# Kernel optimization log

Hardware: AMD Instinct MI355X
Metric: run time of the kernel (lower is better)

## Reference

```python
import math
import jax
import jax.numpy as jnp
from jax import lax
import numpy as np


D_MODEL = 1024
BATCH = 8
SEQ = 2048
DEPTH = 4

RMS_EPS = 1e-6
LN_EPS = 1e-5
NEG_INF = -1e30

NSA_HEADS = 8
NSA_KV_HEADS = 2
NSA_GROUP = NSA_HEADS // NSA_KV_HEADS
HEAD_DIM = 64
CMP_BLOCK = 32
CMP_STRIDE = 16
CMP_HIDDEN = 256
SEL_BLOCK = 64
SEL_TOPK = 16
WINDOW = 512
Q_BLOCK = 64
FORCE_BONUS = 1e4

SSM_HEADS = 8
SSM_HEAD_DIM = 64
SSM_D_INNER = SSM_HEADS * SSM_HEAD_DIM
SSM_GROUPS = 2
SSM_STATE = 128
SSM_CONV = 4
SSM_CHUNK = 128
SSM_BC_DIM = SSM_GROUPS * SSM_STATE
SSM_CONV_DIM = SSM_D_INNER + 2 * SSM_BC_DIM

GMLP_WIDTH = 2 * D_MODEL
GMLP_GROUPS = 8
GMLP_GROUP_DIM = GMLP_WIDTH // GMLP_GROUPS
GMLP_CHUNK = 128

FFN_HIDDEN = -(-8 * D_MODEL // (3 * 256)) * 256

NSA_Q_DIM = NSA_HEADS * HEAD_DIM
NSA_KV_DIM = NSA_KV_HEADS * HEAD_DIM
NSA_GATE_DIM = 3 * NSA_HEADS
EVEN_SPLITS = (NSA_Q_DIM,) + (NSA_KV_DIM,) * 6 + (NSA_GATE_DIM, SSM_D_INNER, SSM_CONV_DIM, SSM_HEADS)
EVEN_SPLIT_POINTS = [int(v) for v in np.cumsum(EVEN_SPLITS)[:-1]]
EVEN_IN_DIM = int(sum(EVEN_SPLITS))
EVEN_MIX_DIM = NSA_Q_DIM + SSM_D_INNER


def rms_norm(x, w):
    xf = x.astype(jnp.float32)
    y = xf * lax.rsqrt(jnp.mean(jnp.square(xf), axis=-1, keepdims=True) + RMS_EPS)
    return (y * w.astype(jnp.float32)).astype(x.dtype)


def layer_norm(x, w, b):
    xf = x.astype(jnp.float32)
    mu = jnp.mean(xf, axis=-1, keepdims=True)
    var = jnp.mean(jnp.square(xf - mu), axis=-1, keepdims=True)
    y = (xf - mu) * lax.rsqrt(var + LN_EPS) * w.astype(jnp.float32) + b.astype(jnp.float32)
    return y.astype(x.dtype)


def masked_softmax(scores, mask):
    p = jax.nn.softmax(jnp.where(mask, scores, NEG_INF), axis=-1)
    return jnp.where(mask, p, 0.0)


def alibi_slopes(n):
    return (2.0 ** (-8.0 * np.arange(1, n + 1) / n)).astype(np.float32)


def compress_blocks(kv, pe, w1, w2):
    s = kv.shape[2]
    n_cmp = (s - CMP_BLOCK) // CMP_STRIDE + 1
    idx = np.arange(n_cmp)[:, None] * CMP_STRIDE + np.arange(CMP_BLOCK)[None, :]
    blocks = kv[:, :, idx] + pe
    blocks = blocks.reshape(blocks.shape[:3] + (CMP_BLOCK * HEAD_DIM,))
    return jax.nn.silu(blocks @ w1) @ w2


def selection_overlap(n_cmp, n_sel):
    cs = np.arange(n_cmp)[:, None] * CMP_STRIDE
    ss = np.arange(n_sel)[None, :] * SEL_BLOCK
    ov = np.minimum(cs + CMP_BLOCK, ss + SEL_BLOCK) - np.maximum(cs, ss)
    return (np.clip(ov, 0, None) / CMP_BLOCK).astype(np.float32)


def nsa_attention(q, kc, vc, ks, vs, kw, vw, gate_logits, cmp_pe, cmp_w1, cmp_w2):
    b, s = q.shape[0], q.shape[1]
    dtype = q.dtype
    f32 = jnp.float32
    g, r, hd = NSA_KV_HEADS, NSA_GROUP, HEAD_DIM
    qg = (q * (hd ** -0.5)).transpose(0, 2, 1, 3).reshape(b, g, r, s, hd)
    kc, vc, ks, vs, kw, vw = [t.transpose(0, 2, 1, 3) for t in (kc, vc, ks, vs, kw, vw)]
    slopes = jnp.asarray(alibi_slopes(NSA_HEADS).reshape(g, r))[:, :, None, None]
    pos = np.arange(s)

    kcb = compress_blocks(kc, cmp_pe[0], cmp_w1[0], cmp_w2[0])
    vcb = compress_blocks(vc, cmp_pe[1], cmp_w1[1], cmp_w2[1])
    n_cmp = kcb.shape[2]
    cmp_end = np.arange(n_cmp) * CMP_STRIDE + CMP_BLOCK - 1
    d_cmp = (pos[:, None] - cmp_end[None, :]).astype(np.float32)
    s_cmp = jnp.einsum('bgrtd,bgcd->bgrtc', qg, kcb).astype(f32) - slopes * d_cmp
    p_cmp = masked_softmax(s_cmp, d_cmp >= 0)
    o_cmp = jnp.einsum('bgrtc,bgcd->bgrtd', p_cmp.astype(dtype), vcb)

    n_sel = s // SEL_BLOCK
    top_k = min(SEL_TOPK, n_sel)
    imp = jnp.einsum('bgrtc,cj->bgtj', p_cmp, jnp.asarray(selection_overlap(n_cmp, n_sel)))
    blk = np.arange(n_sel)[None, :]
    cur = (pos // SEL_BLOCK)[:, None]
    forced = ((blk == 0) | (blk == cur) | (blk == cur - 1)).astype(np.float32) * FORCE_BONUS
    eligible = blk * SEL_BLOCK <= pos[:, None]
    imp = jnp.where(eligible, imp + forced, -1.0)
    _, sel_idx = lax.top_k(imp, top_k)

    nqb = s // Q_BLOCK
    q_blocks = qg.reshape(b, g, r, nqb, Q_BLOCK, hd).transpose(3, 0, 1, 2, 4, 5)
    idx_blocks = sel_idx.reshape(b, g, nqb, Q_BLOCK, top_k).transpose(2, 0, 1, 3, 4)
    ks_blk = ks.reshape(b, g, n_sel, SEL_BLOCK, hd)
    vs_blk = vs.reshape(b, g, n_sel, SEL_BLOCK, hd)
    pad = ((0, 0), (0, 0), (WINDOW, 0), (0, 0))
    kw_pad = jnp.pad(kw, pad)
    vw_pad = jnp.pad(vw, pad)
    gather_blocks = jax.vmap(jax.vmap(lambda kv, ix: kv[ix]))
    n_key_sel = top_k * SEL_BLOCK
    n_key_win = Q_BLOCK + WINDOW

    def query_block(args):
        qi, q_blk, ix = args
        start = qi * Q_BLOCK
        t = start + jnp.arange(Q_BLOCK)
        k_sel = gather_blocks(ks_blk, ix).reshape(b, g, Q_BLOCK, n_key_sel, hd)
        v_sel = gather_blocks(vs_blk, ix).reshape(b, g, Q_BLOCK, n_key_sel, hd)
        s_pos = (ix[..., None] * SEL_BLOCK + jnp.arange(SEL_BLOCK)).reshape(b, g, Q_BLOCK, n_key_sel)
        d_sel = (t[:, None] - s_pos)[:, :, None]
        s_sel = jnp.einsum('bgrqd,bgqkd->bgrqk', q_blk, k_sel).astype(f32) - slopes * d_sel.astype(f32)
        o_sel = jnp.einsum('bgrqk,bgqkd->bgrqd', masked_softmax(s_sel, d_sel >= 0).astype(dtype), v_sel)
        k_win = lax.dynamic_slice_in_dim(kw_pad, start, n_key_win, axis=2)
        v_win = lax.dynamic_slice_in_dim(vw_pad, start, n_key_win, axis=2)
        w_pos = start - WINDOW + jnp.arange(n_key_win)
        d_win = t[:, None] - w_pos[None, :]
        s_win = jnp.einsum('bgrqd,bgkd->bgrqk', q_blk, k_win).astype(f32) - slopes * d_win.astype(f32)
        win_mask = (d_win >= 0) & (d_win < WINDOW) & (w_pos >= 0)[None, :]
        o_win = jnp.einsum('bgrqk,bgkd->bgrqd', masked_softmax(s_win, win_mask).astype(dtype), v_win)
        return o_sel, o_win

    o_sel, o_win = lax.map(query_block, (jnp.arange(nqb), q_blocks, idx_blocks))
    o_sel = o_sel.transpose(1, 2, 3, 0, 4, 5).reshape(b, g, r, s, hd)
    o_win = o_win.transpose(1, 2, 3, 0, 4, 5).reshape(b, g, r, s, hd)

    gates = jax.nn.sigmoid(gate_logits.astype(f32)).astype(dtype).transpose(0, 2, 1, 3).reshape(b, g, r, s, 3)
    out = gates[..., 0:1] * o_cmp + gates[..., 1:2] * o_sel + gates[..., 2:3] * o_win
    return out.reshape(b, NSA_HEADS, s, hd).transpose(0, 2, 1, 3).reshape(b, s, NSA_HEADS * hd)


def causal_depthwise_conv(x, w, bias):
    ch = x.shape[-1]
    y = lax.conv_general_dilated(x, w[:, None, :].astype(x.dtype), window_strides=(1,),
                                 padding=[(SSM_CONV - 1, 0)], dimension_numbers=('NWC', 'WIO', 'NWC'),
                                 feature_group_count=ch)
    return y + bias.astype(x.dtype)


def ssd_chunked(x, a, bm, cm):
    b, s, h, p = x.shape
    g, n = bm.shape[2], bm.shape[3]
    r = h // g
    c, l = s // SSM_CHUNK, SSM_CHUNK
    x = x.reshape(b, c, l, g, r, p)
    bm = bm.reshape(b, c, l, g, n)
    cm = cm.reshape(b, c, l, g, n)
    a_cs = jnp.cumsum(a.reshape(b, c, l, g, r).transpose(0, 3, 4, 1, 2), axis=-1)
    causal = np.tril(np.ones((l, l), dtype=bool))
    decay_in = jnp.exp(jnp.where(causal, a_cs[..., :, None] - a_cs[..., None, :], -jnp.inf))
    cb = jnp.einsum('bclgn,bcsgn->bgcls', cm, bm)
    y_diag = jnp.einsum('bgrcls,bcsgrp->bclgrp', cb[:, :, None] * decay_in, x)
    decay_states = jnp.exp(a_cs[..., -1:] - a_cs)
    states = jnp.einsum('bcsgn,bgrcs,bcsgrp->bcgrpn', bm, decay_states, x)
    chunk_decay = jnp.exp(a_cs[..., -1])

    def step(carry, inp):
        st, dec = inp
        return carry * dec[..., None, None] + st, carry

    init = jnp.zeros((b, g, r, p, n), jnp.float32)
    _, prev = lax.scan(step, init, (states.transpose(1, 0, 2, 3, 4, 5), chunk_decay.transpose(3, 0, 1, 2)))
    prev = prev.transpose(1, 0, 2, 3, 4, 5)
    y_off = jnp.einsum('bclgn,bcgrpn,bgrcl->bclgrp', cm, prev, jnp.exp(a_cs))
    return (y_diag + y_off).reshape(b, s, h, p)


def mamba2_mixer(z, xbc, dt, conv_w, conv_b, dt_bias, a_log, d_skip, norm_w):
    b, s = z.shape[0], z.shape[1]
    dtype = z.dtype
    f32 = jnp.float32
    xbc = jax.nn.silu(causal_depthwise_conv(xbc, conv_w, conv_b))
    xs, bm, cm = jnp.split(xbc, [SSM_D_INNER, SSM_D_INNER + SSM_BC_DIM], axis=-1)
    xs = xs.reshape(b, s, SSM_HEADS, SSM_HEAD_DIM).astype(f32)
    bm = bm.reshape(b, s, SSM_GROUPS, SSM_STATE).astype(f32)
    cm = cm.reshape(b, s, SSM_GROUPS, SSM_STATE).astype(f32)
    dt = jax.nn.softplus(dt.astype(f32) + dt_bias.astype(f32))
    a = -jnp.exp(a_log.astype(f32))
    y = ssd_chunked(xs * dt[..., None], dt * a, bm, cm)
    y = y + xs * d_skip.astype(f32)[:, None]
    gsz = SSM_D_INNER // SSM_GROUPS
    y = y.reshape(b, s, SSM_GROUPS, gsz) * jax.nn.silu(z.astype(f32)).reshape(b, s, SSM_GROUPS, gsz)
    y = rms_norm(y, norm_w.reshape(SSM_GROUPS, gsz))
    return y.reshape(b, s, SSM_D_INNER).astype(dtype)


def attn_ssm_mixer(h, w_in, w_out, cmp_pe, cmp_w1, cmp_w2, conv_w, conv_b, dt_bias, a_log, d_skip, norm_w):
    b, s = h.shape[0], h.shape[1]
    q, kc, vc, ks, vs, kw, vw, gl, z, xbc, dt = jnp.split(h @ w_in, EVEN_SPLIT_POINTS, axis=-1)
    kv = [t.reshape(b, s, NSA_KV_HEADS, HEAD_DIM) for t in (kc, vc, ks, vs, kw, vw)]
    o_attn = nsa_attention(q.reshape(b, s, NSA_HEADS, HEAD_DIM), kv[0], kv[1], kv[2], kv[3], kv[4], kv[5],
                           gl.reshape(b, s, NSA_HEADS, 3), cmp_pe, cmp_w1, cmp_w2)
    o_ssm = mamba2_mixer(z, xbc, dt, conv_w, conv_b, dt_bias, a_log, d_skip, norm_w)
    return jnp.concatenate([o_attn, o_ssm], axis=-1) @ w_out


def chunked_gmlp(h, w_in, ln_w, ln_b, w_s, b_s, w_out):
    b, s = h.shape[0], h.shape[1]
    u, v = jnp.split(jax.nn.gelu(h @ w_in, approximate=False), 2, axis=-1)
    v = layer_norm(v, ln_w, ln_b).reshape(b, s // GMLP_CHUNK, GMLP_CHUNK, GMLP_GROUPS, GMLP_GROUP_DIM)
    causal = np.tril(np.ones((GMLP_CHUNK, GMLP_CHUNK), dtype=bool))
# ... rest of the reference not shown
```

## Files before the change

kernel.hip:

```cpp
#include <hip/hip_runtime.h>
#include <cstdio>
#include <cstdint>

namespace pg8 {
#define PG8_LAS __attribute__((address_space(3)))
typedef unsigned short bf16_t;
typedef short bf16x8 __attribute__((ext_vector_type(8)));
typedef float f32x4 __attribute__((ext_vector_type(4)));
typedef unsigned u32x4 __attribute__((ext_vector_type(4)));
typedef float f32x2 __attribute__((ext_vector_type(2)));
constexpr int BM = 256, BK = 64, HALF = 128, HTB = HALF * BK * 2  , STAGE_BYTES = 8 * HTB, NXCD = 8, WGM = 8;

__host__ __device__ __forceinline__ int lds_byte(int r, int c) { const int st = (r >> 4) * 2 + (c >> 5), rr = r & 15, cc = c & 31, ob = rr * 64 + cc * 2; return st * 1024 + (ob ^ (((ob >> 9) & 1) << 5)); }
__host__ __device__ __forceinline__ void stage_rc(int b, int& R, int& C) { const int st = b / 1024, sb = b % 1024, swz = sb ^ (((sb >> 9) & 1) << 5); R = (st >> 1) * 16 + swz / 64; C = (st & 1) * 32 + (swz % 64) / 2; }
__host__ __device__ __forceinline__ int perm32(int rho) { const int n = rho >> 4, i = rho & 15; return 8 * (i >> 2) + 4 * n + (i & 3); }

struct Unit { int pm, pn; };
struct Gemm { const bf16_t* A; const bf16_t* Bt; int M, N, K, lda; };

struct StaticOrder {
    int nM, nN, nwg, G, c;
    __host__ __device__ void init(int M, int N, int G_, int c_) { nM = M / BM; nN = N / BM; nwg = nM * nN; G = G_; c = c_; }
    __host__ __device__ bool next(int i, Unit& u) const {
        const long L = (long)i * G + c; if (L >= nwg) return false;
// ... 217 lines not shown
            PG8_BAR; PG8_WAIT_L(0); PG8_MMA(0, 1, At, B1); PG8_BAR;
            PG8_LDA(At, 1, 1); PG8_STAGE(PG8_SA(1, 0), a3, voffA);
            PG8_BAR; PG8_WAIT_L(0); PG8_MMA(1, 0, At, B0); PG8_BAR; PG8_SCHED;
            PG8_STAGE(PG8_SB(1, 1), b3 + hstepB, voffB);
            PG8_WAIT_V(6); PG8_BAR; PG8_MMA(1, 1, At, B1); PG8_BAR;
            }
        }
        if constexpr (ALIGN_EPI) { if (wr == 0) PG8_BAR; }
        if constexpr (!Epi::AFTER_DRAIN) { E(acc, cur, wr, wc, fr, fq); S.done(cur); }
        if (!has_next) break;
#pragma unroll
        for (int a = 0; a < 2; ++a)
#pragma unroll
            for (int b = 0; b < 2; ++b)
#pragma unroll
                for (int m = 0; m < 4; ++m)
#pragma unroll
                    for (int n = 0; n < 2; ++n) acc[a][b][m][n] = (f32x4){0.f, 0.f, 0.f, 0.f};
        cur = nxt; cA = nA; cB = nB; ++ui;
        if constexpr (ALIGN_EPI) { if (wr == 1) PG8_BAR; }
    }
    PG8_WAIT_V(0);
    if constexpr (!ALIGN_EPI) { if (wr == 0) PG8_BAR; }
    PG8_BAR;
    if constexpr (Epi::AFTER_DRAIN) { E.fused(acc, cur, wr, wc, fr, fq, lds, wid, lane); S.done(cur); }
#undef PG8_SA
#undef PG8_SB
#undef PG8_STAGE
#undef PG8_LDA
#undef PG8_LDB
#undef PG8_MMA
#undef PG8_WAIT_V
#undef PG8_WAIT_L
#undef PG8_BAR
#undef PG8_SCHED
}
}

constexpr int NWAVES = 8;
constexpr int BATCH = 8, SEQ = 2048, D = 1024, M = BATCH * SEQ, FFH = 2816, DEPTH = 4;
constexpr int EV_IN = 2848, EV_IN_PAD = 3072;
constexpr float RMS_EPS = 1e-6f, LN_EPS = 1e-5f;

constexpr size_t MiB = 1u << 20;
constexpr size_t WS_CTL = 0, CTL_ZERO_BYTES = 64 * 1024;
constexpr size_t WS_SMALL = 1 * MiB;
constexpr size_t WS_WFFN = 2 * MiB, WFFN_STRIDE = 17301504;
constexpr size_t WS_WEV = 68 * MiB, WEV_STRIDE = 10 * MiB;
constexpr size_t WS_WOD = 88 * MiB, WOD_STRIDE = 12 * MiB;
constexpr size_t WS_A = 112 * MiB;
constexpr size_t WS_BIG = 144 * MiB;
constexpr size_t WS_Q = WS_BIG, WS_KV = WS_BIG + 16 * MiB, WS_Z = WS_BIG + 40 * MiB, WS_XBC = WS_BIG + 56 * MiB, WS_GLDT = WS_BIG + 88 * MiB, WS_YD = WS_BIG + 90 * MiB  ,
                 WS_SST = WS_BIG + 106 * MiB  , WS_CCONV = WS_BIG + 122 * MiB  , WS_H1 = WS_BIG + 130 * MiB, WS_KCB = WS_BIG + 132 * MiB, WS_YEV = WS_BIG;
constexpr size_t WS_ACSG = WS_SMALL + 64 * 1024  , WS_ATOT = WS_SMALL + 640 * 1024  ;
constexpr size_t WS_T = WS_BIG, WS_YFF = WS_BIG + 88 * MiB;
constexpr size_t WS_U = WS_BIG, WS_V = WS_BIG + 64 * MiB, WS_ST = WS_BIG + 128 * MiB, WS_YOD = WS_BIG + 64 * MiB;
constexpr size_t WS_END = 280 * MiB;
constexpr int CW_BAR = 4096;

constexpr int SCR_BYTES = 152 * 1024;
constexpr int MISC_OFF = SCR_BYTES;
constexpr int LDS_BYTES = SCR_BYTES + 512;

#define GAS __attribute__((address_space(1)))
#define LAS __attribute__((address_space(3)))
typedef unsigned short bf16;
typedef unsigned v4u __attribute__((ext_vector_type(4)));
typedef unsigned v2u __attribute__((ext_vector_type(2)));
typedef float f32x4 __attribute__((ext_vector_type(4)));
typedef float f32x2 __attribute__((ext_vector_type(2)));
typedef GAS unsigned gu32;
#define RLX_AGENT __ATOMIC_RELAXED, __HIP_MEMORY_SCOPE_AGENT
#define LDS_WAIT() asm volatile("s_waitcnt lgkmcnt(0)" ::: "memory")
#define VM_WAIT() asm volatile("s_waitcnt vmcnt(0)" ::: "memory")
__device__ __forceinline__ unsigned f2bf(float f) { unsigned u = __builtin_bit_cast(unsigned, f); return (u + 0x7fffu + ((u >> 16) & 1u)) >> 16; }
__device__ __forceinline__ unsigned pk2(float lo, float hi) { return f2bf(lo) | (f2bf(hi) << 16); }
__device__ __forceinline__ float bflo(unsigned w) { return __builtin_bit_cast(float, w << 16); }
__device__ __forceinline__ float bfhi(unsigned w) { return __builtin_bit_cast(float, w & 0xffff0000u); }
__device__ __forceinline__ float bf2f(bf16 h) { return __builtin_bit_cast(float, (unsigned)h << 16); }
__device__ __forceinline__ float wave_sum(float v) {
#pragma unroll
    for (int o = 1; o < 64; o <<= 1) v += __shfl_xor(v, o);
    return v;
}
__device__ __forceinline__ float wave_max(float v) {
#pragma unroll
    for (int o = 1; o < 64; o <<= 1) v = fmaxf(v, __shfl_xor(v, o));
    return v;
}
__device__ __forceinline__ float silu_f(float x) { return x / (1.0f + __expf(-x)); }
__device__ __forceinline__ float sigmoid_f(float x) { return 1.0f / (1.0f + __expf(-x)); }

__device__ __forceinline__ int flane() { return (int)__builtin_amdgcn_mbcnt_hi(~0u, __builtin_amdgcn_mbcnt_lo(~0u, 0u)); }
#define XB_TMO      128
#define XB_XCNT(j)  (256  + 64 * (j))
#define XB_XSUB(j)  (1280 + 64 * (j))
#define XB_XGEN(j)  (2304 + 64 * (j))
#define XB_TOP      3328
#define XB_TOPGEN   3392
#define XCD_BAR_WORDS 3456
#define XB_SPIN_CAP (1u << 22)

__device__ __forceinline__ unsigned xb_ld(unsigned* p)              { return __hip_atomic_load(p, __ATOMIC_RELAXED, __HIP_MEMORY_SCOPE_AGENT); }
__device__ __forceinline__ unsigned xb_add(unsigned* p, unsigned v) { return __hip_atomic_fetch_add(p, v, __ATOMIC_RELAXED, __HIP_MEMORY_SCOPE_AGENT); }
__device__ __forceinline__ unsigned xb_xcc_id() { return (unsigned)__builtin_amdgcn_s_getreg((3 << 11) | 20) & 0xFu; }
#define XB_SPIN(cond, bar) do { unsigned _sp = 0; while (cond) { __builtin_amdgcn_s_sleep(1); \
// ... 36 lines not shown
            if (og + 1u == (tg + 1u) * nx) xb_add(&bar[XB_TOPGEN], 1u);
            else XB_SPIN(xb_ld(&bar[XB_TOPGEN]) == tg, bar);
            __builtin_amdgcn_fence(__ATOMIC_ACQUIRE, "agent");
            xb_add(&bar[XB_XGEN(b.x)], 1u);
            asm volatile("s_waitcnt vmcnt(0)" ::: "memory");
        } else {
            XB_SPIN(xb_ld(&bar[XB_XGEN(b.x)]) == gen, bar);
            __builtin_amdgcn_fence(__ATOMIC_ACQUIRE, "agent");
            asm volatile("s_waitcnt vmcnt(0)" ::: "memory");
        }
    }
    __syncthreads();
}

struct Frame {
    LAS unsigned char* lds;
    unsigned char* ws;
    int tid, lane, wave, G, bid;
    float* out;
};

enum InIdx { I_X = 0, I_GAINS, I_WG, I_WU, I_WD, I_EVIN, I_EVOUT, I_PE, I_CW1, I_CW2, I_CONVW, I_CONVB, I_DTB, I_ALOG, I_DSKIP, I_SNORM, I_ODIN, I_LNW, I_LNB, I_WS, I_BS, I_ODOUT };

__device__ __forceinline__ const float* inp(const Frame& F, int i) {
    volatile LAS unsigned* t = (volatile LAS unsigned*)(F.lds + MISC_OFF) + 32 + 2 * i;
    const unsigned lo = __builtin_amdgcn_readfirstlane(t[0]), hi = __builtin_amdgcn_readfirstlane(t[1]);
    return (const float*)(((unsigned long long)hi << 32) | lo);
}
struct TJob { const float* W; int K, N; bf16* dst; int mode; const float* gain; int gain_lo; int row_off; };
__device__ __forceinline__ int evin_row(int n) {
    if (n < 1280) return n;
    if (n < 1304) return 2816 + (n - 1280);
    if (n < 1816) return 1280 + (n - 1304);
    if (n < 2840) return 1792 + (n - 1816);
    return 2840 + (n - 2840);
}
__device__ __forceinline__ void transpose_item(const TJob& J, int local, LAS float* scr, int lane) {
    const int nblk = J.N / 32, kb = local / nblk, nb = local % nblk, k0 = 64 * kb, n0 = 32 * nb;
#pragma unroll 8
    for (int i = 0; i < 32; ++i) { const int kk = 2 * i + (lane >> 5), k = k0 + kk; float g = 1.0f; if (J.gain != nullptr && k >= J.gain_lo) g = J.gain[k];
        scr[kk * 33 + (lane & 31)] = J.W[(size_t)k * J.N + n0 + (lane & 31)] * g; }
    LDS_WAIT(); asm volatile("" ::: "memory");
    const int c = lane & 7;
#pragma unroll
    for (int j = 0; j < 4; ++j) { const int n = (lane >> 3) + 8 * j, nn = n0 + n; const LAS float* s = scr + (8 * c) * 33 + n;
        int dr; float sc = 1.0f;
        if (J.mode == 0) dr = J.row_off + nn; else if (J.mode == 1) dr = 256 * (nn >> 7) + (nn & 127) + J.row_off; else { dr = evin_row(nn); if (nn < 512) sc = 0.125f * 1.4426950408889634f; }
        v4u o; o.x = pk2(s[0 * 33] * sc, s[1 * 33] * sc); o.y = pk2(s[2 * 33] * sc, s[3 * 33] * sc); o.z = pk2(s[4 * 33] * sc, s[5 * 33] * sc); o.w = pk2(s[6 * 33] * sc, s[7 * 33] * sc);
        *(v4u*)(J.dst + (size_t)dr * J.K + k0 + 8 * c) = o; }
    LDS_WAIT(); asm volatile("" ::: "memory");
}
constexpr int IT_FFN = 16 * 88, IT_EVIN = 16 * 89, IT_EVOUT = 16 * 32, IT_W1 = 32 * 8, IT_ODIN = 16 * 128, IT_ODOUT = 32 * 32;
constexpr int IT_EV = IT_EVIN + IT_EVOUT + 2 * IT_W1, IT_OD = IT_ODIN + IT_ODOUT;
constexpr int N_TRANS = 12 * IT_FFN + 2 * IT_EV + 2 * IT_OD;
__device__ __forceinline__ void get_job(Frame& F, int it, TJob& J, int& local) {
    if (it < 12 * IT_FFN) { const int L = it / (3 * IT_FFN), r = it % (3 * IT_FFN), w = r / IT_FFN; local = r % IT_FFN;
        bf16* base = (bf16*)(F.ws + WS_WFFN + (size_t)L * WFFN_STRIDE);
        if (w == 0) J = TJob{inp(F, I_WG) + (size_t)L * D * FFH, D, FFH, base, 1, inp(F, I_GAINS) + (L * 4 + 2) * D, 0, 0};
        else if (w == 1) J = TJob{inp(F, I_WU) + (size_t)L * D * FFH, D, FFH, base, 1, inp(F, I_GAINS) + (L * 4 + 2) * D, 0, 128};
        else J = TJob{inp(F, I_WD) + (size_t)L * FFH * D, FFH, D, base + (size_t)5632 * 1024, 0, nullptr, 0, 0};
        return; }
    it -= 12 * IT_FFN;
    if (it < 2 * IT_EV) { const int i = it / IT_EV; int r = it % IT_EV; unsigned char* base = F.ws + WS_WEV + (size_t)i * WEV_STRIDE;
        if (r < IT_EVIN) { local = r; J = TJob{inp(F, I_EVIN) + (size_t)i * D * EV_IN, D, EV_IN, (bf16*)base, 2, inp(F, I_GAINS) + (2 * i * 4 + 0) * D, 0, 0}; return; } r -= IT_EVIN;
        if (r < IT_EVOUT) { local = r; J = TJob{inp(F, I_EVOUT) + (size_t)i * D * D, D, D, (bf16*)(base + 6 * MiB), 0, inp(F, I_SNORM) + i * 512 - 512, 512, 0}; return; } r -= IT_EVOUT;
        const int kv = r / IT_W1; local = r % IT_W1;
        J = TJob{inp(F, I_CW1) + (size_t)(i * 2 + kv) * 2048 * 256, 2048, 256, (bf16*)(base + 8 * MiB), 0, nullptr, 0, kv * 256}; return; }
    it -= 2 * IT_EV;
    { const int i = it / IT_OD; int r = it % IT_OD; unsigned char* base = F.ws + WS_WOD + (size_t)i * WOD_STRIDE;
        if (r < IT_ODIN) { local = r; J = TJob{inp(F, I_ODIN) + (size_t)i * D * 4096, D, 4096, (bf16*)base, 0, inp(F, I_GAINS) + ((2 * i + 1) * 4 + 0) * D, 0, 0}; return; } r -= IT_ODIN;
        local = r; J = TJob{inp(F, I_ODOUT) + (size_t)i * 2048 * D, 2048, D, (bf16*)(base + 8 * MiB), 0, nullptr, 0, 0}; }
}
__device__ __forceinline__ void rms_row_to_bf16(const float* xrow, bf16* orow, int lane) {
    const f32x4* xr = (const f32x4*)xrow + lane;
    f32x4 v[4]; float s = 0.f;
#pragma unroll
    for (int j = 0; j < 4; ++j) { v[j] = xr[64 * j]; s += (v[j].x * v[j].x + v[j].y * v[j].y) + (v[j].z * v[j].z + v[j].w * v[j].w); }
    const float rstd = 1.0f / sqrtf(wave_sum(s) * (1.f / D) + RMS_EPS);
    v2u* o8 = (v2u*)orow + lane;
#pragma unroll
    for (int j = 0; j < 4; ++j) o8[64 * j] = (v2u){pk2(v[j].x * rstd, v[j].y * rstd), pk2(v[j].z * rstd, v[j].w * rstd)};
}
__device__ __forceinline__ void p0_prologue(Frame& F) {
    LAS float* scr = (LAS float*)(F.lds + F.wave * 16384);
    const int gw = F.bid * NWAVES + F.wave, NGW = F.G * NWAVES;
    for (int it = gw; it < N_TRANS; it += NGW) { TJob J; int local; get_job(F, it, J, local); transpose_item(J, local, scr, F.lane); }
    float* bias1 = (float*)(F.ws + WS_SMALL);
    for (int o = gw; o < 1024; o += NGW) { const int ik = o >> 8, j = o & 255; const float* pe = inp(F, I_PE) + (size_t)ik * 2048; const float* w1 = inp(F, I_CW1) + (size_t)ik * 2048 * 256 + j;
        float s = 0.f;
        for (int t = 0; t < 32; ++t) { const int k = t * 64 + F.lane; s += pe[k] * w1[(size_t)k * 256]; }
        s = wave_sum(s); if (F.lane == 0) bias1[o] = s; }
    for (int m = gw; m < M; m += NGW) rms_row_to_bf16(inp(F, I_X) + (size_t)m * D, (bf16*)(F.ws + WS_A) + (size_t)m * D, F.lane);
}

__device__ __forceinline__ void rowpass(Frame& F, const bf16* Y, const float* hin, float* hout, bf16* aout, const float* gain) {
    const int gw = F.bid * NWAVES + F.wave, NGW = F.G * NWAVES, lane = F.lane;
    f32x4 gv[4];
#pragma unroll
    for (int j = 0; j < 4; ++j) gv[j] = ((const f32x4*)gain)[lane + 64 * j];
    for (int m = gw; m < M; m += NGW) {
        const v2u* yr = (const v2u*)(Y + (size_t)m * D) + lane; const f32x4* hr = (const f32x4*)(hin + (size_t)m * D) + lane;
        f32x4 y[4], h[4]; float s = 0.f;
#pragma unroll
        for (int j = 0; j < 4; ++j) { const v2u w = yr[64 * j]; y[j] = (f32x4){bflo(w.x), bfhi(w.x), bflo(w.y), bfhi(w.y)}; h[j] = hr[64 * j];
            s += (y[j].x * y[j].x + y[j].y * y[j].y) + (y[j].z * y[j].z + y[j].w * y[j].w); }
        const float rstd = 1.0f / sqrtf(wave_sum(s) * (1.f / D) + RMS_EPS);
        float s2 = 0.f;
#pragma unroll
        for (int j = 0; j < 4; ++j) { h[j] = h[j] + y[j] * rstd * gv[j]; s2 += (h[j].x * h[j].x + h[j].y * h[j].y) + (h[j].z * h[j].z + h[j].w * h[j].w); }
        f32x4* ho = (f32x4*)(hout + (size_t)m * D) + lane;
#pragma unroll
        for (int j = 0; j < 4; ++j) ho[64 * j] = h[j];
        if (aout != nullptr) {
            const float r2 = 1.0f / sqrtf(wave_sum(s2) * (1.f / D) + RMS_EPS);
            v2u* o8 = (v2u*)(aout + (size_t)m * D) + lane;
#pragma unroll
            for (int j = 0; j < 4; ++j) o8[64 * j] = (v2u){pk2(h[j].x * r2, h[j].y * r2), pk2(h[j].z * r2, h[j].w * r2)};
        }
    }
}

__device__ __forceinline__ void compress2(Frame& F, int ie, int b0) {
    const bf16* H1 = (const bf16*)(F.ws + WS_H1); bf16* KCB = (bf16*)(F.ws + WS_KCB);
    const int nb = F.G - b0; if (F.bid < b0) return;
    for (int idx = (F.bid - b0) * 512 + F.tid; idx < 4096 * 64; idx += nb * 512) {
        const int r = idx >> 6, d = idx & 63, kv = r >> 11; const float* w2 = inp(F, I_CW2) + (size_t)(ie * 2 + kv) * 256 * 64 + d; const bf16* h = H1 + (size_t)r * 256;
        float s = 0.f;
        for (int j = 0; j < 256; j += 2) { const unsigned w = *(const unsigned*)(h + j); s += bflo(w) * w2[(size_t)j * 64]; s += bfhi(w) * w2[(size_t)(j + 1) * 64]; }
        KCB[idx] = (bf16)f2bf(s);
    }
}
typedef short bf16x8v __attribute__((ext_vector_type(8)));
typedef float f32x16 __attribute__((ext_vector_type(16)));
__device__ __forceinline__ int crow(int r, int hi) { return (r & 3) + 8 * (r >> 2) + 4 * hi; }
template <int KS> __device__ __forceinline__ f32x16 mma_rows(const LAS unsigned char* arow, const LAS unsigned char* brow, f32x16 acc) {
#pragma unroll
    for (int ks = 0; ks < KS; ++ks) { const bf16x8v a = *(const LAS bf16x8v*)(arow + ks * 32), b = *(const LAS bf16x8v*)(brow + ks * 32); acc = __builtin_amdgcn_mfma_f32_32x32x16_bf16(a, b, acc, 0, 0, 0); }
    return acc;
}
constexpr int SP = 272;
constexpr int S1_BC = 0, S1_BT = 34816, S1_CM = 69632, S1_XD = 104448, S1_XE = 121856, S1_DT = 139264, S1_ACS = 141312;
static_assert(S1_ACS + 2048 <= SCR_BYTES, "SSM S1 LDS map");
__device__ __forceinline__ float softplus_f(float x) { return fmaxf(x, 0.f) + log1pf(__expf(-fabsf(x))); }

__device__ __forceinline__ void ssm_s1_item(Frame& F, int ie, int item) {
    const int tid = F.tid, lane = F.lane, w = F.wave, r32 = lane & 31, hi = lane >> 5;
    const int g = item & 1, bc = item >> 1, c = bc & 15, b = bc >> 4; const size_t R0 = (size_t)b * SEQ + c * 128;
    LAS unsigned char* L = F.lds;
    LAS float* DT = (LAS float*)(L + S1_DT); LAS float* ACS = (LAS float*)(L + S1_ACS);
    const bf16* X = (const bf16*)(F.ws + WS_XBC); const float* GLDT = (const float*)(F.ws + WS_GLDT);
    bf16* YD = (bf16*)(F.ws + WS_YD); bf16* STg = (bf16*)(F.ws + WS_SST); bf16* CCONV = (bf16*)(F.ws + WS_CCONV); float* ACSG = (float*)(F.ws + WS_ACSG); float* ATOT = (float*)(F.ws + WS_ATOT);
    const float* cw = inp(F, I_CONVW) + (size_t)ie * 4 * 1024; const float* cb = inp(F, I_CONVB) + (size_t)ie * 1024;
    __syncthreads();
    if (w < 4) { const int h = 4 * g + w; const float Ah = -__expf(inp(F, I_ALOG)[ie * 8 + h]), dtb = inp(F, I_DTB)[ie * 8 + h];
        const float d0 = softplus_f(GLDT[(R0 + 2 * lane) * 32 + 24 + h] + dtb), d1 = softplus_f(GLDT[(R0 + 2 * lane + 1) * 32 + 24 + h] + dtb);
        const float a0 = d0 * Ah, a1 = d1 * Ah; float s = a0 + a1;
#pragma unroll
        for (int o = 1; o < 64; o <<= 1) { const float t = __shfl_up(s, o); if (lane >= o) s += t; }
        DT[w * 128 + 2 * lane] = d0; DT[w * 128 + 2 * lane + 1] = d1; ACS[w * 128 + 2 * lane] = s - a1; ACS[w * 128 + 2 * lane + 1] = s;
        ACSG[(R0 + 2 * lane) * 8 + h] = s - a1; ACSG[(R0 + 2 * lane + 1) * 8 + h] = s;
        if (lane == 63) ATOT[(size_t)bc * 8 + h] = s; }
    { const int grp = tid & 31, seg = tid >> 5, isC = grp >> 4, n8 = (grp & 15) * 8, ch = 512 + 256 * isC + 128 * g + n8;
      float wk[4][8], bias[8], xr[4][8];
#pragma unroll
      for (int e = 0; e < 8; ++e) { bias[e] = cb[ch + e];
#pragma unroll
          for (int k = 0; k < 4; ++k) wk[k][e] = cw[k * 1024 + ch + e]; }
#pragma unroll
      for (int j = 0; j < 11; ++j) {
          const int l = 8 * seg - 3 + j; const bool ok = (c * 128 + l) >= 0;
          v4u x = (v4u){0u, 0u, 0u, 0u}; if (ok) x = *(const v4u*)(X + (size_t)((long)R0 + l) * 1024 + ch);
          const int sl = j & 3;
          xr[sl][0] = bflo(x.x); xr[sl][1] = bfhi(x.x); xr[sl][2] = bflo(x.y); xr[sl][3] = bfhi(x.y); xr[sl][4] = bflo(x.z); xr[sl][5] = bfhi(x.z); xr[sl][6] = bflo(x.w); xr[sl][7] = bfhi(x.w);
          if (j >= 3) { float o[8];
#pragma unroll
              for (int e = 0; e < 8; ++e) { float a = bias[e];
#pragma unroll
                  for (int k = 0; k < 4; ++k) a += wk[k][e] * xr[(j - 3 + k) & 3][e];
                  o[e] = silu_f(a); }
              const v4u pk = (v4u){pk2(o[0], o[1]), pk2(o[2], o[3]), pk2(o[4], o[5]), pk2(o[6], o[7])};
              if (isC) { *(LAS v4u*)(L + S1_CM + l * SP + n8 * 2) = pk; *(v4u*)(CCONV + ((size_t)R0 + l) * 256 + g * 128 + n8) = pk; }
              else { *(LAS v4u*)(L + S1_BC + l * SP + n8 * 2) = pk;
#pragma unroll
                  for (int e = 0; e < 8; ++e) *(LAS bf16*)(L + S1_BT + (n8 + e) * SP + l * 2) = (bf16)f2bf(o[e]); } } } }
    __syncthreads();
    const int l0 = 32 * (w >> 1), s0 = 64 * (w & 1);
    f32x16 cb0, cb1;
    { const f32x16 z = {0.f, 0.f, 0.f, 0.f, 0.f, 0.f, 0.f, 0.f, 0.f, 0.f, 0.f, 0.f, 0.f, 0.f, 0.f, 0.f};
      const LAS unsigned char* ar = L + S1_CM + (l0 + r32) * SP + hi * 16;
      cb0 = mma_rows<8>(ar, L + S1_BC + (s0 + r32) * SP + hi * 16, z); cb1 = mma_rows<8>(ar, L + S1_BC + (s0 + 32 + r32) * SP + hi * 16, z); }
    __syncthreads();
#pragma unroll 1
    for (int hh = 0; hh < 4; ++hh) {
        const int h = 4 * g + hh; const float Dk = inp(F, I_DSKIP)[ie * 8 + h];
        { const int cg = tid & 7, seg = tid >> 3, ch = h * 64 + 8 * cg, la = 2 * seg;
          float xv[5][8];
#pragma unroll
          for (int j = 0; j < 5; ++j) { const int l = la - 3 + j; v4u x = (v4u){0u, 0u, 0u, 0u}; if ((c * 128 + l) >= 0) x = *(const v4u*)(X + (size_t)((long)R0 + l) * 1024 + ch);
              xv[j][0] = bflo(x.x); xv[j][1] = bfhi(x.x); xv[j][2] = bflo(x.y); xv[j][3] = bfhi(x.y); xv[j][4] = bflo(x.z); xv[j][5] = bfhi(x.z); xv[j][6] = bflo(x.w); xv[j][7] = bfhi(x.w); }
          const float alast = ACS[hh * 128 + 127], d0 = DT[hh * 128 + la], d1 = DT[hh * 128 + la + 1], e0 = __expf(alast - ACS[hh * 128 + la]), e1 = __expf(alast - ACS[hh * 128 + la + 1]);
#pragma unroll
          for (int e = 0; e < 8; ++e) { float a0 = cb[ch + e], a1 = a0;
#pragma unroll
              for (int k = 0; k < 4; ++k) { const float wv = cw[k * 1024 + ch + e]; a0 += wv * xv[k][e]; a1 += wv * xv[k + 1][e]; }
              const float x0 = silu_f(a0) * d0, x1 = silu_f(a1) * d1;
              *(LAS unsigned*)(L + S1_XD + (8 * cg + e) * SP + la * 2) = pk2(x0, x1); *(LAS unsigned*)(L + S1_XE + (8 * cg + e) * SP + la * 2) = pk2(x0 * e0, x1 * e1); } }
#pragma unroll
        for (int t = 0; t < 2; ++t) { const f32x16 cbv = t == 0 ? cb0 : cb1; const int s = s0 + 32 * t + r32; const float as = ACS[hh * 128 + s];
#pragma unroll
            for (int i = 0; i < 16; ++i) { const int l = l0 + crow(i, hi); float v = 0.f; if (s <= l) v = cbv[i] * __expf(ACS[hh * 128 + l] - as); if (s == l) v += Dk / DT[hh * 128 + l];
                *(LAS bf16*)(L + S1_CM + l * SP + s * 2) = (bf16)f2bf(v); } }
        __syncthreads();
        { const f32x16 z = {0.f, 0.f, 0.f, 0.f, 0.f, 0.f, 0.f, 0.f, 0.f, 0.f, 0.f, 0.f, 0.f, 0.f, 0.f, 0.f};
          const int p0 = 32 * (w & 1);
          const f32x16 y = mma_rows<8>(L + S1_CM + (l0 + r32) * SP + hi * 16, L + S1_XD + (p0 + r32) * SP + hi * 16, z);
#pragma unroll
          for (int i = 0; i < 16; ++i) YD[((size_t)R0 + l0 + crow(i, hi)) * 512 + h * 64 + p0 + r32] = (bf16)f2bf(y[i]);
          const int ps = 32 * (w >> 2), n0 = 32 * (w & 3);
          const f32x16 st = mma_rows<8>(L + S1_XE + (ps + r32) * SP + hi * 16, L + S1_BT + (n0 + r32) * SP + hi * 16, z);
#pragma unroll
          for (int i = 0; i < 16; ++i) STg[(((size_t)bc * 8 + h) * 64 + ps + crow(i, hi)) * 128 + n0 + r32] = (bf16)f2bf(st[i]); }
        __syncthreads();
    }
}

constexpr int S3_PV = 0, S3_CC = 69632, S3_RS = 104448, S3_WT = 105472, S3_EA = 105728;
__device__ __forceinline__ void ssm_s3_item(Frame& F, int item) {
    const int tid = F.tid, lane = F.lane, w = F.wave, r32 = lane & 31, hi = lane >> 5;
    const int g = item & 1, bc = item >> 1, c = bc & 15, b = bc >> 4; const size_t R0 = (size_t)b * SEQ + c * 128;
    LAS unsigned char* L = F.lds; LAS float* RS = (LAS float*)(L + S3_RS); LAS float* WT = (LAS float*)(L + S3_WT); LAS float* EA = (LAS float*)(L + S3_EA);
    const bf16* YD = (const bf16*)(F.ws + WS_YD); const bf16* STg = (const bf16*)(F.ws + WS_SST); const bf16* CCONV = (const bf16*)(F.ws + WS_CCONV); const float* ACSG = (const float*)(F.ws + WS_ACSG); const float* ATOT = (const float*)(F.ws + WS_ATOT);
    const bf16* Z = (const bf16*)(F.ws + WS_Z); bf16* O = (bf16*)(F.ws + WS_A);
    __syncthreads();
    { const int hh = tid >> 7, l = tid & 127; EA[tid] = __expf(ACSG[(R0 + l) * 8 + 4 * g + hh]); }
    if (tid < 64) { const int hh = tid >> 4, cp = tid & 15, h = 4 * g + hh; float s = 0.f; for (int c2 = cp + 1; c2 < c; ++c2) s += ATOT[((size_t)(b * 16 + c2)) * 8 + h]; WT[tid] = cp < c ? __expf(s) : 0.f; }
    for (int idx = tid; idx < 128 * 16; idx += 512) { const int l = idx >> 4, n8 = (idx & 15) * 8; *(LAS v4u*)(L + S3_CC + l * SP + n8 * 2) = *(const v4u*)(CCONV + ((size_t)R0 + l) * 256 + g * 128 + n8); }
    __syncthreads();
    for (int idx = tid; idx < 4 * 64 * 16; idx += 512) { const int hh = idx >> 10, p = (idx >> 4) & 63, n8 = (idx & 15) * 8, h = 4 * g + hh;
        float a[8] = {0.f, 0.f, 0.f, 0.f, 0.f, 0.f, 0.f, 0.f};
        for (int c2 = 0; c2 < c; ++c2) { const float wv = WT[hh * 16 + c2]; const v4u x = *(const v4u*)(STg + ((((size_t)(b * 16 + c2)) * 8 + h) * 64 + p) * 128 + n8);
            a[0] += wv * bflo(x.x); a[1] += wv * bfhi(x.x); a[2] += wv * bflo(x.y); a[3] += wv * bfhi(x.y); a[4] += wv * bflo(x.z); a[5] += wv * bfhi(x.z); a[6] += wv * bflo(x.w); a[7] += wv * bfhi(x.w); }
        *(LAS v4u*)(L + S3_PV + (hh * 64 + p) * SP + n8 * 2) = (v4u){pk2(a[0], a[1]), pk2(a[2], a[3]), pk2(a[4], a[5]), pk2(a[6], a[7])}; }
    __syncthreads();
    const int l0 = 32 * (w >> 1), p0 = 32 * (w & 1);
#pragma unroll 1
    for (int pass = 0; pass < 2; ++pass) {
        float ss[16];
#pragma unroll
        for (int i = 0; i < 16; ++i) ss[i] = pass == 0 ? 0.f : 1.0f / sqrtf((RS[(l0 + crow(i, hi)) * 2] + RS[(l0 + crow(i, hi)) * 2 + 1]) * (1.f / 256.f) + RMS_EPS);
#pragma unroll 1
        for (int hh = 0; hh < 4; ++hh) { const int h = 4 * g + hh; const f32x16 z = {0.f, 0.f, 0.f, 0.f, 0.f, 0.f, 0.f, 0.f, 0.f, 0.f, 0.f, 0.f, 0.f, 0.f, 0.f, 0.f};
            const f32x16 yo = mma_rows<8>(L + S3_CC + (l0 + r32) * SP + hi * 16, L + S3_PV + (hh * 64 + p0 + r32) * SP + hi * 16, z);
            const size_t base = (R0 + l0 + 4 * hi) * 512 + h * 64 + p0 + r32; const bf16* ydp = YD + base; const bf16* zp = Z + base; const LAS float* eap = EA + hh * 128 + l0 + 4 * hi;
            bf16* op = O + (R0 + l0 + 4 * hi) * 1024 + 512 + g * 256 + hh * 64 + p0 + r32;
#pragma unroll
            for (int i = 0; i < 16; ++i) { const int ro = (i & 3) + 8 * (i >> 2);
                const float y = bf2f(ydp[ro * 512]) + yo[i] * eap[ro]; const float t = y * silu_f(bf2f(zp[ro * 512]));
                if (pass == 0) ss[i] += t * t; else op[ro * 1024] = (bf16)f2bf(t * ss[i]); }
        }
        if (pass == 0) {
#pragma unroll
            for (int i = 0; i < 16; ++i) { float s = ss[i]; s += __shfl_xor(s, 1); s += __shfl_xor(s, 2); s += __shfl_xor(s, 4); s += __shfl_xor(s, 8); s += __shfl_xor(s, 16); if (r32 == 0) RS[(l0 + crow(i, hi)) * 2 + (w & 1)] = s; }
            __syncthreads();
        }
    }
}

typedef __attribute__((address_space(3))) const unsigned char* lds_cp;
typedef short v4i16_t __attribute__((ext_vector_type(4)));
__device__ __forceinline__ v4i16_t vtr(lds_cp p) { return __builtin_amdgcn_ds_read_tr16_b64_v4i16((__attribute__((address_space(3))) v4i16_t*)p); }
constexpr int AM_K = 0, AM_V = 16384, AM_PS = 32768, AM_IMP = 65536, AM_RS = 73728;
constexpr float LOG2E = 1.4426950408889634f;
__device__ __forceinline__ unsigned pkbf(float lo, float hi) { return pk2(lo, hi); }

struct AttnStage { v4u k, v; };
__device__ __forceinline__ void am_stage_load(AttnStage& s, const bf16* kb, const bf16* vb, int j, int wid, int lane) {
    s.k = *(const v4u*)(kb + (size_t)(64 * j + lane) * 64 + wid * 8);
    s.v = *(const v4u*)(vb + (size_t)(64 * j + 16 * (wid & 3) + (lane >> 2)) * 64 + (wid >> 2) * 32 + (lane & 3) * 8);
}
__device__ __forceinline__ void am_stage_write(const AttnStage& s, LAS unsigned char* L, int slot, int wid, int lane) {
    *(LAS v4u*)(L + AM_K + slot * 8192 + wid * 1024 + lane * 16) = s.k; *(LAS v4u*)(L + AM_V + slot * 8192 + wid * 1024 + lane * 16) = s.v;
}
__device__ __forceinline__ void am_qkt(f32x16& p0, f32x16& p1, lds_cp kslot, const bf16x8v (&qr)[5], bf16x8v kaug0, bf16x8v kaug1, int r32, int hi) {
    const f32x16 z = {0.f, 0.f, 0.f, 0.f, 0.f, 0.f, 0.f, 0.f, 0.f, 0.f, 0.f, 0.f, 0.f, 0.f, 0.f, 0.f};
    lds_cp kb = kslot + hi * 1024 + r32 * 16;
    p0 = __builtin_amdgcn_mfma_f32_32x32x16_bf16(kaug0, qr[4], z, 0, 0, 0); p1 = __builtin_amdgcn_mfma_f32_32x32x16_bf16(kaug1, qr[4], z, 0, 0, 0);
#pragma unroll
    for (int d0 = 0; d0 < 4; ++d0) { const bf16x8v b0 = *(const LAS bf16x8v*)(kb + d0 * 2048), b1 = *(const LAS bf16x8v*)(kb + d0 * 2048 + 512);
        p0 = __builtin_amdgcn_mfma_f32_32x32x16_bf16(b0, qr[d0], p0, 0, 0, 0); p1 = __builtin_amdgcn_mfma_f32_32x32x16_bf16(b1, qr[d0], p1, 0, 0, 0); }
}
__device__ __forceinline__ void am_pv(f32x16 (&o)[2], lds_cp vb, bf16x8v pa0, bf16x8v pa1, bf16x8v pa2, bf16x8v pa3) {
#pragma unroll
    for (int d0 = 0; d0 < 2; ++d0) {
        v4i16_t lo[4], hh[4];
#pragma unroll
// ... 172 lines not shown
    bf16* up = U + (row0 + t0 + 4 * hi) * 2048 + g * 256 + db0 * 32 + r32; const float* bp = bsg + t0 + 4 * hi;
#pragma unroll
    for (int i = 0; i < 16; ++i) { const int ro = (i & 3) + 8 * (i >> 2); const float bs = bp[ro];
#pragma unroll
        for (int q = 0; q < 4; ++q) { bf16* o = up + (size_t)ro * 2048 + q * 32; *o = (bf16)f2bf(bf2f(*o) * (acc[q][i] + bs)); }
        if ((i & 3) == 3) asm volatile("" ::: "memory"); }
}

enum Kind { K_PREP = 0, K_G1, K_E3, K_E4, K_E5, K_GY, K_RP, K_G3, K_G5, K_O2 };
constexpr int N_PHASES = 33;
struct Args { const float* in[22]; float* out; unsigned char* ws; int ph_lo, ph_hi; };

__global__ void __launch_bounds__(NWAVES * 64, 2) mk_fwd(Args args) {
    extern __shared__ __attribute__((aligned(16))) unsigned char lds_raw[];
    Frame F;
    F.lds = (LAS unsigned char*)(uintptr_t)0u  ; F.ws = args.ws; F.out = args.out;
    F.wave = __builtin_amdgcn_readfirstlane(threadIdx.x >> 6); F.G = gridDim.x; F.bid = blockIdx.x;
    volatile LAS unsigned* MISC = (volatile LAS unsigned*)((LAS unsigned char*)lds_raw + MISC_OFF);
    { const int t0 = threadIdx.x; if (t0 < 32) MISC[t0] = 0u;
      if (t0 >= 64 && t0 < 64 + 22) { const unsigned long long pv = (unsigned long long)args.in[t0 - 64]; MISC[32 + 2 * (t0 - 64)] = (unsigned)pv; MISC[33 + 2 * (t0 - 64)] = (unsigned)(pv >> 32); } }
    __syncthreads();
    const int wave0 = __builtin_amdgcn_readfirstlane(threadIdx.x >> 6);
    XcdBarrier bar = xcd_barrier_post((unsigned*)(F.ws + WS_CTL) + CW_BAR, MISC + 8);

    for (int p = args.ph_lo; p < args.ph_hi; ++p) {
        int L = 0, k = 0, kind = K_PREP, var = 0;
        if (p > 0) { const int q = p - 1; if (q < 9) { L = 0; k = q; } else if (q < 16) { L = 1; k = q - 9; } else if (q < 25) { L = 2; k = q - 16; } else { L = 3; k = q - 25; }
            if ((L & 1) == 0) { kind = (int)((0x657654321ull >> (4 * k)) & 15ull); var = (int)((0x110000000ull >> (4 * k)) & 15ull); }
            else { kind = (int)((0x6576598ull >> (4 * k)) & 15ull); var = (int)((0x1102200ull >> (4 * k)) & 15ull); } }
        { unsigned long long wsv = (unsigned long long)args.ws, outv = (unsigned long long)args.out; int wv = wave0, bidv = blockIdx.x, gv = gridDim.x;
          asm volatile("" : "+s"(wsv), "+s"(outv), "+s"(bidv), "+s"(gv), "+s"(wv));
          int tidv = (wv << 6) | flane(); asm volatile("" : "+v"(tidv));
          F.ws = (unsigned char*)wsv; F.out = (float*)outv; F.tid = tidv; F.lane = tidv & 63; F.wave = wv; F.G = gv; F.bid = bidv; }
        const int ie = L >> 1;
        unsigned char* wev = F.ws + WS_WEV + (size_t)ie * WEV_STRIDE; unsigned char* wod = F.ws + WS_WOD + (size_t)ie * WOD_STRIDE; unsigned char* wff = F.ws + WS_WFFN + (size_t)L * WFFN_STRIDE;
        switch (kind) {
        case K_PREP:
#ifndef NO_P0
            p0_prologue(F);
#endif
            break;
        case K_G1: {
#ifndef NO_K_G1
            pg8::Gemm g{(const bf16*)(F.ws + WS_A), (const bf16*)wev, M, EV_IN_PAD, D, D}; pg8::StaticOrder S; S.init(M, EV_IN_PAD, F.G, F.bid);
            pg8::EpiProj E{(bf16*)(F.ws + WS_Q), (bf16*)(F.ws + WS_KV), (bf16*)(F.ws + WS_Z), (bf16*)(F.ws + WS_XBC), (float*)(F.ws + WS_GLDT)};
            pg8::gemm_phase<pg8::EpiProj, pg8::StaticOrder, true, true>(F.lds, g, S, E, F.tid);
#endif
            } break;
        case K_E3: {
#ifndef NO_K_E3
            pg8::Gemm g{(const bf16*)(F.ws + WS_KV), (const bf16*)(wev + 8 * MiB), 4096, 512, 2048, 1024}; pg8::CmpOrder S{F.bid};
            pg8::EpiCmp E{(bf16*)(F.ws + WS_H1), (const float*)(F.ws + WS_SMALL) + ie * 512};
            pg8::gemm_phase<pg8::EpiCmp, pg8::CmpOrder, true, true>(F.lds, g, S, E, F.tid);
            for (int it = F.bid; it < 256; it += F.G) ssm_s1_item(F, ie, it);
#endif
            } break;
        case K_E4:
#ifndef NO_E4
            compress2(F, ie, 0);
#endif
            break;
        case K_E5: {
#ifndef NO_S3
            for (int it = F.bid; it < 256; it += F.G) ssm_s3_item(F, it);
#endif
#ifndef NO_E5
            for (int u = F.bid; u < 256; u += F.G) { const int bg = u & 15, s = u >> 4; attn_unit(F, bg, 31 - s); attn_unit(F, bg, s); }
#endif
            } break;
        case K_GY: {
#ifndef NO_K_GY
            const bf16* A = var == 0 ? (const bf16*)(F.ws + WS_A) : var == 1 ? (const bf16*)(F.ws + WS_T) : (const bf16*)(F.ws + WS_U);
            const bf16* W = var == 0 ? (const bf16*)(wev + 6 * MiB) : var == 1 ? (const bf16*)(wff + (size_t)5632 * 1024 * 2) : (const bf16*)(wod + 8 * MiB);
            const int K = var == 0 ? 1024 : var == 1 ? FFH : 2048; bf16* Y = (bf16*)(F.ws + (var == 0 ? WS_YEV : var == 1 ? WS_YFF : WS_YOD));
            pg8::Gemm g{A, W, M, D, K, K}; pg8::StaticOrder S; S.init(M, D, F.G, F.bid); pg8::EpiBf16Plain E{Y, D};
            pg8::gemm_phase<pg8::EpiBf16Plain, pg8::StaticOrder, true, true>(F.lds, g, S, E, F.tid);
#endif
            } break;
        case K_RP: {
            const bf16* Y = (const bf16*)(F.ws + (var == 0 ? WS_YEV : var == 1 ? WS_YFF : WS_YOD)); const bool mixer = (var != 1);
            const float* hin = (L == 0 && mixer) ? inp(F, I_X) : F.out; bf16* aout = (L == DEPTH - 1 && !mixer) ? nullptr : (bf16*)(F.ws + WS_A);
            rowpass(F, Y, hin, F.out, aout, inp(F, I_GAINS) + (L * 4 + (mixer ? 1 : 3)) * D); } break;
        case K_G3: {
#ifndef NO_K_G3
            pg8::Gemm g{(const bf16*)(F.ws + WS_A), (const bf16*)wff, M, 2 * FFH, D, D}; pg8::StaticOrder S; S.init(M, 2 * FFH, F.G, F.bid);
            pg8::EpiSwiGLU E{(bf16*)(F.ws + WS_T), FFH};
            pg8::gemm_phase<pg8::EpiSwiGLU, pg8::StaticOrder, true, true>(F.lds, g, S, E, F.tid);
#endif
            } break;
        case K_G5: {
#ifndef NO_K_G5
            pg8::Gemm g{(const bf16*)(F.ws + WS_A), (const bf16*)wod, M, 4096, D, D}; pg8::StaticOrder S; S.init(M, 4096, F.G, F.bid);
            pg8::EpiGelu E{(bf16*)(F.ws + WS_U), (bf16*)(F.ws + WS_V), (float*)(F.ws + WS_ST)};
            pg8::gemm_phase<pg8::EpiGelu, pg8::StaticOrder, true, true>(F.lds, g, S, E, F.tid);
#endif
            } break;
        case K_O2: {
#ifndef NO_O2
            for (int it = F.bid; it < 1024; it += F.G) gmlp_item(F, ie, it);
#endif
            } break;
        default: break;
        }
        if (p + 1 < args.ph_hi) xcd_barrier(bar, F.wave);
    }
}

#ifndef MK_PER_PHASE
#define MK_PER_PHASE 0
#endif
extern "C" void kernel_launch(void* const* d_in, const int* in_sizes, int n_in, void* d_out, int out_size, void* d_ws, size_t ws_size, hipStream_t stream) {
    static int grid = 0;
// ... 23 lines not shown
```

Baseline: 3.460 ms.

## Use MFMA for compress second layer and precompute SSM inter-chunk state scan

```diff
diff --git a/kernel.hip b/kernel.hip
--- a/kernel.hip
+++ b/kernel.hip
@@ -293,6 +293,7 @@
 constexpr size_t WS_BIG = 144 * MiB;
 constexpr size_t WS_Q = WS_BIG, WS_KV = WS_BIG + 16 * MiB, WS_Z = WS_BIG + 40 * MiB, WS_XBC = WS_BIG + 56 * MiB, WS_GLDT = WS_BIG + 88 * MiB, WS_YD = WS_BIG + 90 * MiB  ,
                  WS_SST = WS_BIG + 106 * MiB  , WS_CCONV = WS_BIG + 122 * MiB  , WS_H1 = WS_BIG + 130 * MiB, WS_KCB = WS_BIG + 132 * MiB, WS_YEV = WS_BIG;
+constexpr size_t WS_W2T = WS_SMALL + 768 * 1024  ;
 constexpr size_t WS_ACSG = WS_SMALL + 64 * 1024  , WS_ATOT = WS_SMALL + 640 * 1024  ;
 constexpr size_t WS_T = WS_BIG, WS_YFF = WS_BIG + 88 * MiB;
 constexpr size_t WS_U = WS_BIG, WS_V = WS_BIG + 64 * MiB, WS_ST = WS_BIG + 128 * MiB, WS_YOD = WS_BIG + 64 * MiB;
@@ -435,7 +436,8 @@
 }
 constexpr int IT_FFN = 16 * 88, IT_EVIN = 16 * 89, IT_EVOUT = 16 * 32, IT_W1 = 32 * 8, IT_ODIN = 16 * 128, IT_ODOUT = 32 * 32;
 constexpr int IT_EV = IT_EVIN + IT_EVOUT + 2 * IT_W1, IT_OD = IT_ODIN + IT_ODOUT;
-constexpr int N_TRANS = 12 * IT_FFN + 2 * IT_EV + 2 * IT_OD;
+constexpr int IT_W2 = 4 * 2;
+constexpr int N_TRANS = 12 * IT_FFN + 2 * IT_EV + 2 * IT_OD + 4 * IT_W2;
 __device__ __forceinline__ void get_job(Frame& F, int it, TJob& J, int& local) {
     if (it < 12 * IT_FFN) { const int L = it / (3 * IT_FFN), r = it % (3 * IT_FFN), w = r / IT_FFN; local = r % IT_FFN;
         bf16* base = (bf16*)(F.ws + WS_WFFN + (size_t)L * WFFN_STRIDE);
@@ -450,6 +452,8 @@
         const int kv = r / IT_W1; local = r % IT_W1;
         J = TJob{inp(F, I_CW1) + (size_t)(i * 2 + kv) * 2048 * 256, 2048, 256, (bf16*)(base + 8 * MiB), 0, nullptr, 0, kv * 256}; return; }
     it -= 2 * IT_EV;
+    if (it >= 2 * IT_OD) { it -= 2 * IT_OD; const int ik = it / IT_W2; local = it % IT_W2;
+        J = TJob{inp(F, I_CW2) + (size_t)ik * 256 * 64, 256, 64, (bf16*)(F.ws + WS_W2T) + (size_t)ik * 64 * 256, 0, nullptr, 0, 0}; return; }
     { const int i = it / IT_OD; int r = it % IT_OD; unsigned char* base = F.ws + WS_WOD + (size_t)i * WOD_STRIDE;
         if (r < IT_ODIN) { local = r; J = TJob{inp(F, I_ODIN) + (size_t)i * D * 4096, D, 4096, (bf16*)base, 0, inp(F, I_GAINS) + ((2 * i + 1) * 4 + 0) * D, 0, 0}; return; } r -= IT_ODIN;
         local = r; J = TJob{inp(F, I_ODOUT) + (size_t)i * 2048 * D, 2048, D, (bf16*)(base + 8 * MiB), 0, nullptr, 0, 0}; }
@@ -503,15 +507,34 @@
     }
 }
 
-__device__ __forceinline__ void compress2(Frame& F, int ie, int b0) {
-    const bf16* H1 = (const bf16*)(F.ws + WS_H1); bf16* KCB = (bf16*)(F.ws + WS_KCB);
-    const int nb = F.G - b0; if (F.bid < b0) return;
-    for (int idx = (F.bid - b0) * 512 + F.tid; idx < 4096 * 64; idx += nb * 512) {
-        const int r = idx >> 6, d = idx & 63, kv = r >> 11; const float* w2 = inp(F, I_CW2) + (size_t)(ie * 2 + kv) * 256 * 64 + d; const bf16* h = H1 + (size_t)r * 256;
-        float s = 0.f;
-        for (int j = 0; j < 256; j += 2) { const unsigned w = *(const unsigned*)(h + j); s += bflo(w) * w2[(size_t)j * 64]; s += bfhi(w) * w2[(size_t)(j + 1) * 64]; }
-        KCB[idx] = (bf16)f2bf(s);
-    }
+__device__ __forceinline__ void compress2_mfma(Frame& F, int ie) {
+    const int gw = F.bid * NWAVES + F.wave; if (gw >= 128) return;
+    const int lane = F.lane, r32 = lane & 31, hi = lane >> 5, r0 = 32 * gw, kv = r0 >> 11;
+    const bf16* H1 = (const bf16*)(F.ws + WS_H1) + (size_t)(r0 + r32) * 256 + hi * 8; const bf16* W2 = (const bf16*)(F.ws + WS_W2T) + (size_t)(ie * 2 + kv) * 64 * 256 + (size_t)r32 * 256 + hi * 8;
+    bf16* KCB = (bf16*)(F.ws + WS_KCB);
+    typedef short bf16x8w __attribute__((ext_vector_type(8))); typedef float f32x16w __attribute__((ext_vector_type(16)));
+    f32x16w c0 = {0.f, 0.f, 0.f, 0.f, 0.f, 0.f, 0.f, 0.f, 0.f, 0.f, 0.f, 0.f, 0.f, 0.f, 0.f, 0.f}, c1 = c0;
+#pragma unroll 4
+    for (int ks = 0; ks < 16; ++ks) { const bf16x8w av = *(const bf16x8w*)(H1 + ks * 16), b0 = *(const bf16x8w*)(W2 + ks * 16), b1 = *(const bf16x8w*)(W2 + 32 * 256 + ks * 16);
+        c0 = __builtin_amdgcn_mfma_f32_32x32x16_bf16(av, b0, c0, 0, 0, 0); c1 = __builtin_amdgcn_mfma_f32_32x32x16_bf16(av, b1, c1, 0, 0, 0); }
+#pragma unroll
+    for (int i = 0; i < 16; ++i) { const int row = r0 + (i & 3) + 8 * (i >> 2) + 4 * hi; KCB[(size_t)row * 64 + r32] = (bf16)f2bf(c0[i]); KCB[(size_t)row * 64 + 32 + r32] = (bf16)f2bf(c1[i]); }
+}
+__device__ __forceinline__ void ssm_scan_chunks(Frame& F) {
+    const int idx = F.bid * 512 + F.tid; if (idx >= 8 * 8 * 64 * 16) return;
+    const int n8 = (idx & 15) * 8, p = (idx >> 4) & 63, h = (idx >> 10) & 7, b = idx >> 13;
+    bf16* ST = (bf16*)(F.ws + WS_SST) + (((size_t)(b * 16) * 8 + h) * 64 + p) * 128 + n8; const float* AT = (const float*)(F.ws + WS_ATOT) + (size_t)(b * 16) * 8 + h;
+    v4u st[16]; float dec[16];
+#pragma unroll
+    for (int c = 0; c < 16; ++c) { st[c] = *(const v4u*)(ST + (size_t)c * 65536); dec[c] = __expf(AT[c * 8]); }
+    float z0 = 0.f; asm volatile("" : "+v"(z0));
+    float cr[8] = {z0, z0, z0, z0, z0, z0, z0, z0};
+#pragma unroll
+    for (int c = 0; c < 16; ++c) {
+        *(v4u*)(ST + (size_t)c * 65536) = (v4u){pk2(cr[0], cr[1]), pk2(cr[2], cr[3]), pk2(cr[4], cr[5]), pk2(cr[6], cr[7])};
+        const v4u x = st[c]; const float d = dec[c];
+        cr[0] = cr[0] * d + bflo(x.x); cr[1] = cr[1] * d + bfhi(x.x); cr[2] = cr[2] * d + bflo(x.y); cr[3] = cr[3] * d + bfhi(x.y);
+        cr[4] = cr[4] * d + bflo(x.z); cr[5] = cr[5] * d + bfhi(x.z); cr[6] = cr[6] * d + bflo(x.w); cr[7] = cr[7] * d + bfhi(x.w); }
 }
 typedef short bf16x8v __attribute__((ext_vector_type(8)));
 typedef float f32x16 __attribute__((ext_vector_type(16)));
@@ -612,18 +635,13 @@
     const int tid = F.tid, lane = F.lane, w = F.wave, r32 = lane & 31, hi = lane >> 5;
     const int g = item & 1, bc = item >> 1, c = bc & 15, b = bc >> 4; const size_t R0 = (size_t)b * SEQ + c * 128;
     LAS unsigned char* L = F.lds; LAS float* RS = (LAS float*)(L + S3_RS); LAS float* WT = (LAS float*)(L + S3_WT); LAS float* EA = (LAS float*)(L + S3_EA);
-    const bf16* YD = (const bf16*)(F.ws + WS_YD); const bf16* STg = (const bf16*)(F.ws + WS_SST); const bf16* CCONV = (const bf16*)(F.ws + WS_CCONV); const float* ACSG = (const float*)(F.ws + WS_ACSG); const float* ATOT = (const float*)(F.ws + WS_ATOT);
+    const bf16* YD = (const bf16*)(F.ws + WS_YD); const bf16* STg = (const bf16*)(F.ws + WS_SST); const bf16* CCONV = (const bf16*)(F.ws + WS_CCONV); const float* ACSG = (const float*)(F.ws + WS_ACSG);
     const bf16* Z = (const bf16*)(F.ws + WS_Z); bf16* O = (bf16*)(F.ws + WS_A);
     __syncthreads();
     { const int hh = tid >> 7, l = tid & 127; EA[tid] = __expf(ACSG[(R0 + l) * 8 + 4 * g + hh]); }
-    if (tid < 64) { const int hh = tid >> 4, cp = tid & 15, h = 4 * g + hh; float s = 0.f; for (int c2 = cp + 1; c2 < c; ++c2) s += ATOT[((size_t)(b * 16 + c2)) * 8 + h]; WT[tid] = cp < c ? __expf(s) : 0.f; }
     for (int idx = tid; idx < 128 * 16; idx += 512) { const int l = idx >> 4, n8 = (idx & 15) * 8; *(LAS v4u*)(L + S3_CC + l * SP + n8 * 2) = *(const v4u*)(CCONV + ((size_t)R0 + l) * 256 + g * 128 + n8); }
-    __syncthreads();
     for (int idx = tid; idx < 4 * 64 * 16; idx += 512) { const int hh = idx >> 10, p = (idx >> 4) & 63, n8 = (idx & 15) * 8, h = 4 * g + hh;
-        float a[8] = {0.f, 0.f, 0.f, 0.f, 0.f, 0.f, 0.f, 0.f};
-        for (int c2 = 0; c2 < c; ++c2) { const float wv = WT[hh * 16 + c2]; const v4u x = *(const v4u*)(STg + ((((size_t)(b * 16 + c2)) * 8 + h) * 64 + p) * 128 + n8);
-            a[0] += wv * bflo(x.x); a[1] += wv * bfhi(x.x); a[2] += wv * bflo(x.y); a[3] += wv * bfhi(x.y); a[4] += wv * bflo(x.z); a[5] += wv * bfhi(x.z); a[6] += wv * bflo(x.w); a[7] += wv * bfhi(x.w); }
-        *(LAS v4u*)(L + S3_PV + (hh * 64 + p) * SP + n8 * 2) = (v4u){pk2(a[0], a[1]), pk2(a[2], a[3]), pk2(a[4], a[5]), pk2(a[6], a[7])}; }
+        *(LAS v4u*)(L + S3_PV + (hh * 64 + p) * SP + n8 * 2) = *(const v4u*)(STg + ((((size_t)(b * 16 + c)) * 8 + h) * 64 + p) * 128 + n8); }
     __syncthreads();
     const int l0 = 32 * (w >> 1), p0 = 32 * (w & 1);
 #pragma unroll 1
@@ -902,12 +920,13 @@
             pg8::Gemm g{(const bf16*)(F.ws + WS_KV), (const bf16*)(wev + 8 * MiB), 4096, 512, 2048, 1024}; pg8::CmpOrder S{F.bid};
             pg8::EpiCmp E{(bf16*)(F.ws + WS_H1), (const float*)(F.ws + WS_SMALL) + ie * 512};
             pg8::gemm_phase<pg8::EpiCmp, pg8::CmpOrder, true, true>(F.lds, g, S, E, F.tid);
-            for (int it = F.bid; it < 256; it += F.G) ssm_s1_item(F, ie, it);
+            if (F.bid >= 16) for (int it = F.bid - 16; it < 256; it += F.G - 16) ssm_s1_item(F, ie, it);
+
 #endif
             } break;
         case K_E4:
 #ifndef NO_E4
-            compress2(F, ie, 0);
+            compress2_mfma(F, ie); ssm_scan_chunks(F);
 #endif
             break;
         case K_E5: {
```

After: 3.132 ms. 1.1x faster.
